# Performance work log

Hardware: AMD Instinct MI355X
Metric: run time of the kernel (lower is better)

Reference implementation:

```python
"""Hybrid decoder trunk: 4 layers of parallel head-group token mixing (Hymba-style) between a
macaron pair of half-step SwiGLU FFNs, then a final RMSNorm.

Per layer:
  x = x + 1/2 * SwiGLU_1(RMSNorm(x))
  h = RMSNorm(x); one combined input projection h @ W_in, whose columns are partitioned into
      A: sliding-window GQA (window 128) with per-head attention sinks, rotary q/k
      B: LongNet-style dilated sliding-window attention, (window, dilation) in
         {(128,1),(512,4),(2048,16)}, keys gathered by stride, branches combined per head by
         their softmax denominators, rotary q/k
      C: Griffin recurrent block: causal depthwise conv(4) -> RG-LRU, times GeLU gate branch
  x = x + concat(A, B, C) @ W_out
  x = x + 1/2 * SwiGLU_2(RMSNorm(x))
Inputs: x (BATCH, SEQ, D_MODEL) float32, positions (BATCH, SEQ) int32, per-layer stacked weights.
Output: (BATCH, SEQ, D_MODEL).
"""
import jax, jax.numpy as jnp
from jax import lax

D_MODEL = 1024
BATCH = 2
SEQ = 16384
DEPTH = 4

HEAD_DIM = 64
A_Q_HEADS = 4
A_KV_HEADS = 2
A_WINDOW = 128
B_HEADS = 6
B_BRANCHES = ((128, 1), (512, 4), (2048, 16))
C_WIDTH = 384
C_BLOCKS = 6
C_CONV = 4
C_EXP = 8.0
D_FF = 2816
BLOCK = 128
ROPE_THETA = 10000.0
EPS = 1e-6
SCALE = HEAD_DIM ** -0.5

A_WIDTH = A_Q_HEADS * HEAD_DIM
A_KV_WIDTH = A_KV_HEADS * HEAD_DIM
B_WIDTH = B_HEADS * HEAD_DIM
MIX_WIDTH = A_WIDTH + B_WIDTH + C_WIDTH
IN_SPLIT_SIZES = (A_WIDTH, A_KV_WIDTH, A_KV_WIDTH, B_WIDTH, B_WIDTH, B_WIDTH, C_WIDTH, C_WIDTH)
IN_COLS = A_WIDTH + 2 * A_KV_WIDTH + 3 * B_WIDTH + 2 * C_WIDTH


def rms_norm(x, g):
    xf = x.astype(jnp.float32)
    y = xf * lax.rsqrt(jnp.mean(xf * xf, axis=-1, keepdims=True) + EPS)
    return (y * g.astype(jnp.float32)).astype(x.dtype)


def swiglu(x, w_gate, w_up, w_down):
    return (jax.nn.silu(x @ w_gate) * (x @ w_up)) @ w_down


def rope_tables(positions):
    inv = 1.0 / (ROPE_THETA ** (jnp.arange(0, HEAD_DIM, 2, dtype=jnp.float32) / HEAD_DIM))
    ang = positions.astype(jnp.float32)[..., None] * inv
    return jnp.cos(ang), jnp.sin(ang)


def apply_rope(x, cos, sin):
    x1, x2 = jnp.split(x.astype(jnp.float32), 2, axis=-1)
    c = cos[:, :, None, :]
    s = sin[:, :, None, :]
    return jnp.concatenate([x1 * c - x2 * s, x2 * c + x1 * s], axis=-1).astype(x.dtype)


def banded_attention(q, k, v, max_dist):
    """Causal banded softmax attention in 128-query blocks.
    q: (N, G, L, hd); k, v: (N, L, hd). Key j is visible to query i iff 0 <= i - j <= max_dist.
    Returns normalised output (N, G, L, hd) and log-sum-exp of the scores (N, G, L) in float32."""
    n, g, L, hd = q.shape
    n_prev = -(-max_dist // BLOCK)
    nb = -(-L // BLOCK)
    Lp = nb * BLOCK
    qb = jnp.pad(q, ((0, 0), (0, 0), (0, Lp - L), (0, 0))).reshape(n, g, nb, BLOCK, hd)
    pad = ((0, 0), (n_prev * BLOCK, Lp - L), (0, 0))
    kp = jnp.pad(k, pad)
    vp = jnp.pad(v, pad)
    kb = jnp.concatenate([kp[:, j * BLOCK:j * BLOCK + Lp].reshape(n, nb, BLOCK, hd) for j in range(n_prev + 1)], axis=2)
    vb = jnp.concatenate([vp[:, j * BLOCK:j * BLOCK + Lp].reshape(n, nb, BLOCK, hd) for j in range(n_prev + 1)], axis=2)
    q_pos = jnp.arange(Lp).reshape(nb, BLOCK, 1)
    k_pos = (jnp.arange(nb)[:, None] * BLOCK + jnp.arange((n_prev + 1) * BLOCK)[None, :] - n_prev * BLOCK)[:, None, :]
    dist = q_pos - k_pos
    mask = (dist >= 0) & (dist <= max_dist) & (k_pos >= 0)
    s = jnp.einsum('ngbqd,nbkd->ngbqk', qb, kb).astype(jnp.float32) * SCALE
    s = jnp.where(mask, s, -jnp.inf)
    m = jnp.max(s, axis=-1, keepdims=True)
    p = jnp.exp(s - m)
    l = jnp.sum(p, axis=-1, keepdims=True)
    o = jnp.einsum('ngbqk,nbkd->ngbqd', p.astype(v.dtype), vb).astype(jnp.float32) / l
    lse = (m + jnp.log(l))[..., 0]
    o = o.reshape(n, g, Lp, hd)[:, :, :L].astype(v.dtype)
    lse = lse.reshape(n, g, Lp)[:, :, :L]
    return o, lse


def swa_sink_mixer(q, k, v, sinks):
    """Sliding-window GQA with per-head sink logits. q: (B,S,4,hd), k/v: (B,S,2,hd), sinks: (4,)."""
    b, s = q.shape[:2]
    g = A_Q_HEADS // A_KV_HEADS
    qh = q.reshape(b, s, A_KV_HEADS, g, HEAD_DIM).transpose(0, 2, 3, 1, 4).reshape(b * A_KV_HEADS, g, s, HEAD_DIM)
    kh = k.transpose(0, 2, 1, 3).reshape(b * A_KV_HEADS, s, HEAD_DIM)
    vh = v.transpose(0, 2, 1, 3).reshape(b * A_KV_HEADS, s, HEAD_DIM)
    o, lse = banded_attention(qh, kh, vh, A_WINDOW - 1)
    sink = jnp.tile(sinks.astype(jnp.float32).reshape(A_KV_HEADS, g), (b, 1))[:, :, None]
    o = o * jax.nn.sigmoid(lse - sink)[..., None].astype(o.dtype)
    return o.reshape(b, A_KV_HEADS, g, s, HEAD_DIM).transpose(0, 3, 1, 2, 4).reshape(b, s, A_WIDTH)


def dilated_mixer(q, k, v):
    """Mixture of dilated causal windows per head. q, k, v: (B, S, H, hd).
    Branch (w, d): query t attends t, t-d, ..., t-w, gathered by stride as the residue-class
    subsequence t mod d, then a banded window of w/d over it. Branches combined with weights
    proportional to their softmax denominators."""
    b, s, h, hd = q.shape
    outs, lses = [], []
    for window, d in B_BRANCHES:
        def gather(t):
            return t.reshape(b, s // d, d, h, hd).transpose(0, 3, 2, 1, 4).reshape(b * h * d, s // d, hd)
        o, lse = banded_attention(gather(q)[:, None], gather(k), gather(v), window // d)
        outs.append(o[:, 0].reshape(b, h, d, s // d, hd).transpose(0, 3, 2, 1, 4).reshape(b, s, h, hd))
        lses.append(lse[:, 0].reshape(b, h, d, s // d).transpose(0, 3, 2, 1).reshape(b, s, h))
    w = jax.nn.softmax(jnp.stack(lses, axis=-1), axis=-1)
    o = outs[0] * w[..., 0:1].astype(q.dtype)
    for i in range(1, len(B_BRANCHES)):
        o = o + outs[i] * w[..., i:i + 1].astype(q.dtype)
    return o.reshape(b, s, B_WIDTH)


def _lru_combine(left, right):
    a1, b1 = left
    a2, b2 = right
    return a1 * a2, a2 * b1 + b2


def rglru_mixer(xc, gate, conv_w, conv_b, w_r, b_r, w_i, b_i, lam, positions):
    """Griffin recurrent block. xc, gate: (B, S, C_WIDTH)."""
    b, s, c = xc.shape
    xp = jnp.pad(xc, ((0, 0), (C_CONV - 1, 0), (0, 0)))
    y = conv_b + conv_w[0] * xp[:, C_CONV - 1:C_CONV - 1 + s]
    for j in range(1, C_CONV):
        y = y + conv_w[j] * xp[:, C_CONV - 1 - j:C_CONV - 1 - j + s]
    yb = y.reshape(b, s, C_BLOCKS, c // C_BLOCKS)
    r = jax.nn.sigmoid(jnp.einsum('bshi,hij->bshj', yb, w_r) + b_r).reshape(b, s, c)
    ig = jax.nn.sigmoid(jnp.einsum('bshi,hij->bshj', yb, w_i) + b_i).reshape(b, s, c)
    log_a = -C_EXP * r.astype(jnp.float32) * jax.nn.softplus(-lam.astype(jnp.float32))
    reset = (positions == 0)[..., None]
    a = jnp.where(reset, 0.0, jnp.exp(log_a))
    mult = jnp.where(reset, 1.0, jnp.sqrt(-jnp.expm1(2.0 * log_a)))
    bx = mult * (ig * y).astype(jnp.float32)
    _, hs = lax.associative_scan(_lru_combine, (a, bx), axis=1)
    return (hs * jax.nn.gelu(gate.astype(jnp.float32))).astype(xc.dtype)


def _split_cols(proj):
    out, start = [], 0
    for size in IN_SPLIT_SIZES:
        out.append(proj[..., start:start + size])
        start += size
    return out


def setup_inputs(seed: int = 0) -> dict:
    key = jax.random.key(seed)
    ks = jax.random.split(key, 24)
    f32 = jnp.float32
    L = DEPTH
    nrm = lambda k, shape, scale: jax.random.normal(k, shape, f32) * scale
    a0 = jax.random.uniform(ks[14], (L, C_WIDTH), f32, minval=0.9, maxval=0.999)
    return {
        "x": jax.random.normal(ks[0], (BATCH, SEQ, D_MODEL), f32),
        "positions": jnp.broadcast_to(jnp.arange(SEQ, dtype=jnp.int32), (BATCH, SEQ)),
        "norm_ffn1": 1.0 + nrm(ks[1], (L, D_MODEL), 0.02),
        "ffn1_gate": nrm(ks[2], (L, D_MODEL, D_FF), D_MODEL ** -0.5),
        "ffn1_up": nrm(ks[3], (L, D_MODEL, D_FF), D_MODEL ** -0.5),
        "ffn1_down": nrm(ks[4], (L, D_FF, D_MODEL), D_FF ** -0.5),
        "norm_mix": 1.0 + nrm(ks[5], (L, D_MODEL), 0.02),
        "w_in": nrm(ks[6], (L, D_MODEL, IN_COLS), D_MODEL ** -0.5),
        "attn_sinks": nrm(ks[7], (L, A_Q_HEADS), 1.0),
        "conv_w": nrm(ks[8], (L, C_CONV, C_WIDTH), C_CONV ** -0.5),
        "conv_b": nrm(ks[9], (L, C_WIDTH), 0.01),
        "rg_w_r": nrm(ks[10], (L, C_BLOCKS, C_WIDTH // C_BLOCKS, C_WIDTH // C_BLOCKS), (C_WIDTH // C_BLOCKS) ** -0.5),
        "rg_b_r": nrm(ks[11], (L, C_BLOCKS, C_WIDTH // C_BLOCKS), 0.01),
        "rg_w_i": nrm(ks[12], (L, C_BLOCKS, C_WIDTH // C_BLOCKS, C_WIDTH // C_BLOCKS), (C_WIDTH // C_BLOCKS) ** -0.5),
        "rg_b_i": nrm(ks[13], (L, C_BLOCKS, C_WIDTH // C_BLOCKS), 0.01),
        "rg_lambda": jnp.log(a0) - jnp.log1p(-a0),
        "w_out": nrm(ks[15], (L, MIX_WIDTH, D_MODEL), MIX_WIDTH ** -0.5),
        "norm_ffn2": 1.0 + nrm(ks[16], (L, D_MODEL), 0.02),
        "ffn2_gate": nrm(ks[17], (L, D_MODEL, D_FF), D_MODEL ** -0.5),
        "ffn2_up": nrm(ks[18], (L, D_MODEL, D_FF), D_MODEL ** -0.5),
        "ffn2_down": nrm(ks[19], (L, D_FF, D_MODEL), D_FF ** -0.5),
        "norm_final": 1.0 + nrm(ks[20], (D_MODEL,), 0.02),
    }


def reference(x, positions, norm_ffn1, ffn1_gate, ffn1_up, ffn1_down, norm_mix, w_in, attn_sinks,
              conv_w, conv_b, rg_w_r, rg_b_r, rg_w_i, rg_b_i, rg_lambda, w_out,
              norm_ffn2, ffn2_gate, ffn2_up, ffn2_down, norm_final):
    b, s, _ = x.shape
    cos, sin = rope_tables(positions)
    for l in range(DEPTH):
        x = x + 0.5 * swiglu(rms_norm(x, norm_ffn1[l]), ffn1_gate[l], ffn1_up[l], ffn1_down[l])
        h = rms_norm(x, norm_mix[l])
        qa, ka, va, qb, kb, vb, xc, gc = _split_cols(h @ w_in[l])
        qa = apply_rope(qa.reshape(b, s, A_Q_HEADS, HEAD_DIM), cos, sin)
        ka = apply_rope(ka.reshape(b, s, A_KV_HEADS, HEAD_DIM), cos, sin)
        va = va.reshape(b, s, A_KV_HEADS, HEAD_DIM)
        out_a = swa_sink_mixer(qa, ka, va, attn_sinks[l])
        qb = apply_rope(qb.reshape(b, s, B_HEADS, HEAD_DIM), cos, sin)
        kb = apply_rope(kb.reshape(b, s, B_HEADS, HEAD_DIM), cos, sin)
        vb = vb.reshape(b, s, B_HEADS, HEAD_DIM)
        out_b = dilated_mixer(qb, kb, vb)
        out_c = rglru_mixer(xc, gc, conv_w[l], conv_b[l], rg_w_r[l], rg_b_r[l], rg_w_i[l], rg_b_i[l],
                            rg_lambda[l], positions)
        x = x + jnp.concatenate([out_a, out_b, out_c], axis=-1) @ w_out[l]
        x = x + 0.5 * swiglu(rms_norm(x, norm_ffn2[l]), ffn2_gate[l], ffn2_up[l], ffn2_down[l])
    return rms_norm(x, norm_final)
```

## Files before the change

kernel.hip:

```cpp
#include <hip/hip_runtime.h>
#include <hip/hip_cooperative_groups.h>
#include <cstdio>
#include <cstdint>
#include <cmath>
namespace cg = cooperative_groups;
namespace pg8 {
#define PG8_LAS __attribute__((address_space(3)))
typedef unsigned short bf16_t;
typedef short bf16x8 __attribute__((ext_vector_type(8)));
typedef float f32x4 __attribute__((ext_vector_type(4)));
typedef unsigned u32x4 __attribute__((ext_vector_type(4)));
constexpr int BM = 256, BK = 64, HALF = 128, HTB = HALF * BK * 2  , STAGE_BYTES = 8 * HTB, NXCD = 8, WGM = 8;

__host__ __device__ __forceinline__ int lds_byte(int r, int c) { const int st = (r >> 4) * 2 + (c >> 5), rr = r & 15, cc = c & 31, ob = rr * 64 + cc * 2; return st * 1024 + (ob ^ (((ob >> 9) & 1) << 5)); }
__host__ __device__ __forceinline__ void stage_rc(int b, int& R, int& C) { const int st = b / 1024, sb = b % 1024, swz = sb ^ (((sb >> 9) & 1) << 5); R = (st >> 1) * 16 + swz / 64; C = (st & 1) * 32 + (swz % 64) / 2; }
__host__ __device__ __forceinline__ int perm32(int rho) { const int n = rho >> 4, i = rho & 15; return 8 * (i >> 2) + 4 * n + (i & 3); }

struct Unit { int pm, pn; };
struct Gemm { const bf16_t* A; const bf16_t* Bt; int M, N, K; };

struct StaticOrder {
    int nM, nN, nwg, G, c;
    __host__ __device__ void init(int M, int N, int G_, int c_) { nM = M / BM; nN = N / BM; nwg = nM * nN; G = G_; c = c_; }
    __host__ __device__ bool next(int i, Unit& u) const {
        const long L = (long)i * G + c; if (L >= nwg) return false;
        int wgid = (int)L; { const int q = nwg / NXCD, r = nwg % NXCD, xcd = wgid % NXCD, off = wgid / NXCD; wgid = (xcd < r ? xcd * (q + 1) : r * (q + 1) + (xcd - r) * q) + off; }
        const int nig = WGM * nN, gid = wgid / nig, fm = gid * WGM, gsz = (nM - fm) < WGM ? (nM - fm) : WGM;
        u.pm = fm + ((wgid % nig) % gsz); u.pn = (wgid % nig) / gsz; return true;
    }
    __device__ __forceinline__ void a_ready(const Unit&) const {}
    __device__ __forceinline__ void done(const Unit&) const {}
};
}

constexpr int DM = 1024, BATCH = 2, SEQ = 16384, MTOK = BATCH * SEQ, DEPTH = 4, FF = 2816, NGU = 2 * FF, NIN = 2560, INC = 2432;
constexpr int PC_QA = 0, PC_KA = 256, PC_VA = 384, PC_QB = 512, PC_KB = 896, PC_VB = 1280, PC_XC = 1792, PC_GC = 2176;
constexpr int PP = 2696;
constexpr float EPS = 1e-6f;
constexpr float QSCALE = 0.125f * 1.4426950408889634f;

#define LAS __attribute__((address_space(3)))
typedef unsigned short bf16_t;
typedef short bf16x8 __attribute__((ext_vector_type(8)));
typedef short s16x4 __attribute__((ext_vector_type(4)));
typedef float f32x4 __attribute__((ext_vector_type(4)));
typedef float f32x2 __attribute__((ext_vector_type(2)));
typedef float f32x16 __attribute__((ext_vector_type(16)));
typedef unsigned u32x4 __attribute__((ext_vector_type(4)));
typedef unsigned u32x2 __attribute__((ext_vector_type(2)));
typedef __bf16 nbf16x2 __attribute__((ext_vector_type(2)));

__device__ __forceinline__ unsigned pk2(float lo, float hi) { f32x2 v = {lo, hi}; nbf16x2 r = __builtin_convertvector(v, nbf16x2); return __builtin_bit_cast(unsigned, r); }
__device__ __forceinline__ float bf2f(unsigned short h) { return __builtin_bit_cast(float, (unsigned)h << 16); }
__device__ __forceinline__ float bflo(unsigned w) { return __builtin_bit_cast(float, w << 16); }
__device__ __forceinline__ float bfhi(unsigned w) { return __builtin_bit_cast(float, w & 0xffff0000u); }
__device__ __forceinline__ float fast_rcp(float x) { return __builtin_amdgcn_rcpf(x); }
__device__ __forceinline__ float fast_exp2(float x) { return __builtin_amdgcn_exp2f(x); }
__device__ __forceinline__ float sigmoidf_(float x) { return fast_rcp(1.0f + __expf(-x)); }

__device__ __forceinline__ float ssq_row(const float* part, int row) {
    const f32x4* p = (const f32x4*)(part + (size_t)row * 16);
    const f32x4 a = p[0], b = p[1], c = p[2], d = p[3];
    return (((a[0] + a[1]) + (a[2] + a[3])) + ((b[0] + b[1]) + (b[2] + b[3]))) + (((c[0] + c[1]) + (c[2] + c[3])) + ((d[0] + d[1]) + (d[2] + d[3])));
}

namespace pg8 {
__device__ __forceinline__ void rstd8(const float* ssq, int row0, int fq, float (&rstd)[8]) {
    f32x4 q[8];
#pragma unroll
    for (int i = 0; i < 8; ++i) q[i] = *(const f32x4*)(ssq + (size_t)(row0 + (i >> 2) * HALF + (i & 3) * 16) * 16 + 4 * fq);
#pragma unroll
    for (int i = 0; i < 8; ++i) { float s = (q[i][0] + q[i][1]) + (q[i][2] + q[i][3]); s += __shfl_xor(s, 16); s += __shfl_xor(s, 32); rstd[i] = rsqrtf(s * (1.0f / DM) + EPS); }
}
struct EpiGateUp {
    static constexpr bool PERM = true, AFTER_DRAIN = false;
    const float* ssq; bf16_t* act;
    __device__ __forceinline__ void operator()(const f32x4 (&acc)[2][2][4][2], const Unit& u, int wr, int wc, int fr, int fq) const {
        float rstd[8]; rstd8(ssq, u.pm * BM + wr * 64 + fr, fq, rstd);
#pragma unroll
        for (int ai = 0; ai < 2; ++ai)
#pragma unroll
            for (int m = 0; m < 4; ++m) {
                const int row = u.pm * BM + ai * HALF + wr * 64 + m * 16 + fr;
                const float rs = rstd[ai * 4 + m];
                float a[8];
#pragma unroll
                for (int n = 0; n < 2; ++n) {
                    const f32x4 g = acc[ai][0][m][n] * rs, up = acc[ai][1][m][n] * rs;
#pragma unroll
                    for (int e = 0; e < 4; ++e) a[4 * n + e] = g[e] * fast_rcp(1.0f + __expf(-g[e])) * up[e];
// ... 17 lines not shown
        for (int i = 0; i < 8; ++i) {
            if (i + 2 < 8) {
#pragma unroll
                for (int bj = 0; bj < 2; ++bj) b[i + 2][bj] = *(const u32x4*)(p0 + (size_t)(((i + 2) >> 2) * HALF + ((i + 2) & 3) * 16) * DM + bj * HALF);
            }
            const int ai = i >> 2, m = i & 3;
            const int row = u.pm * BM + ai * HALF + wr * 64 + m * 16 + fr;
            float sq = 0.f;
#pragma unroll
            for (int bj = 0; bj < 2; ++bj) {
                const u32x4 bb = b[i][bj];
                const f32x4 a0 = acc[ai][bj][m][0] * scale, a1 = acc[ai][bj][m][1] * scale;
                const float o0 = bflo(bb.x) + a0[0], o1 = bfhi(bb.x) + a0[1], o2 = bflo(bb.y) + a0[2], o3 = bfhi(bb.y) + a0[3];
                const float o4 = bflo(bb.z) + a1[0], o5 = bfhi(bb.z) + a1[1], o6 = bflo(bb.w) + a1[2], o7 = bfhi(bb.w) + a1[3];
                sq += ((o0 * o0 + o1 * o1) + (o2 * o2 + o3 * o3)) + ((o4 * o4 + o5 * o5) + (o6 * o6 + o7 * o7));
                u32x4 w; w.x = pk2(o0, o1); w.y = pk2(o2, o3); w.z = pk2(o4, o5); w.w = pk2(o6, o7);
                *(u32x4*)(p0 + (size_t)(ai * HALF + m * 16) * DM + bj * HALF) = w;
            }
            sq += __shfl_xor(sq, 16); sq += __shfl_xor(sq, 32);
            if (fq == 0) ssq_out[(size_t)row * 16 + u.pn * 4 + wc] = sq;
            asm volatile("" ::: "memory");
        }
    }
};
struct EpiProj {
    static constexpr bool PERM = true, AFTER_DRAIN = false;
    const float* ssq; const float* cosT; const float* sinT; bf16_t* P;
    __device__ __forceinline__ void operator()(const f32x4 (&acc)[2][2][4][2], const Unit& u, int wr, int wc, int fr, int fq) const {
        const int row0 = u.pm * BM + wr * 64 + fr;
        float rstd[8]; rstd8(ssq, row0, fq, rstd);
        const int d1 = 16 * (wc & 1) + 4 * fq;
        const bool rope0 = (u.pn * BM + wc * 32 < PC_VA) || (u.pn * BM + wc * 32 >= PC_QB && u.pn * BM + wc * 32 < PC_VB);
        f32x4 c4[8], s4[8];
#pragma unroll
        for (int i = 0; i < 2; ++i) { const size_t to = (size_t)(row0 + (i >> 2) * HALF + (i & 3) * 16) * 32 + d1; c4[i] = *(const f32x4*)(cosT + to); s4[i] = *(const f32x4*)(sinT + to); }
#pragma unroll
        for (int i = 0; i < 8; ++i) {
            if (i + 2 < 8) { const size_t to = (size_t)(row0 + ((i + 2) >> 2) * HALF + ((i + 2) & 3) * 16) * 32 + d1; c4[i + 2] = *(const f32x4*)(cosT + to); s4[i + 2] = *(const f32x4*)(sinT + to); }
            const int ai = i >> 2, m = i & 3;
            const int row = row0 + ai * HALF + m * 16;
            const float rs = rstd[i];
#pragma unroll
            for (int bj = 0; bj < 2; ++bj) {
                const int cb = u.pn * BM + bj * HALF + wc * 32;
                f32x4 v0 = acc[ai][bj][m][0] * rs, v1 = acc[ai][bj][m][1] * rs;
                const bool rope = (cb < PC_VA) || (cb >= PC_QB && cb < PC_VB);
                const bool isq = (cb < PC_KA) || (cb >= PC_QB && cb < PC_KB);
                if (rope) {
                    const f32x4 o0 = v0 * c4[i] - v1 * s4[i], o1 = v1 * c4[i] + v0 * s4[i];
                    const float qs = isq ? QSCALE : 1.0f;
                    v0 = o0 * qs; v1 = o1 * qs;
                }
                u32x4 w; w.x = pk2(v0[0], v0[1]); w.y = pk2(v0[2], v0[3]); w.z = pk2(v1[0], v1[1]); w.w = pk2(v1[2], v1[3]);
                *(u32x4*)(P + (size_t)row * PP + cb + fq * 8) = w;
            }
            asm volatile("" ::: "memory");
        }
        (void)rope0;
    }
};
}
namespace pg8 {
template <class Epi, class Sched, bool ALIGN_EPI = false, bool SP2 = false>
__device__ __forceinline__ void gemm_phase(PG8_LAS unsigned char* lds, const Gemm g, const Sched& S, const Epi& E, int tid_in) {
    int tid_ = tid_in; asm volatile("" : "+v"(tid_));
    const int tid = tid_, wid = __builtin_amdgcn_readfirstlane(tid >> 6), lane = tid & 63, wr = wid >> 2, wc = wid & 3, fr = lane & 15, fq = lane >> 4;
    const int K = g.K, nt = K / BK;
    unsigned voffA[2], voffB[2];
#pragma unroll
    for (int i = 0; i < 2; ++i) { int R, C; stage_rc(tid * 16 + i * 8192, R, C); const int Rb = Epi::PERM ? ((R & ~31) + perm32(R & 31)) : R;
        voffA[i] = (unsigned)(R * K + C) * 2u; voffB[i] = (unsigned)(Rb * K + C) * 2u; }
    const size_t kstep = (size_t)(BK * 2);
    const size_t hstep = (size_t)HALF * K * 2;
    const size_t tstep = 2 * hstep;
    const unsigned ldsw = (unsigned)wid * 1024u;
    const int aoff = lds_byte(wr * 64 + fr, fq * 8), boff = lds_byte(wc * 32 + fr, fq * 8);
#define PG8_SA(b, h) (((b) * 2 + (h)) * HTB)
#define PG8_SB(b, h) ((4 + (b) * 2 + (h)) * HTB)
#define PG8_STAGE(bufoff, gbase, voff) do { _Pragma("unroll") for (int _i = 0; _i < 2; ++_i) \
        __builtin_amdgcn_global_load_lds((const unsigned*)((const char*)(gbase) + (voff)[_i]), (PG8_LAS unsigned*)(lds + (bufoff) + ldsw + _i * 8192), 16, 0, 0); } while (0)
#define PG8_LDA(dst, b, h) do { _Pragma("unroll") for (int m = 0; m < 4; ++m) _Pragma("unroll") for (int k = 0; k < 2; ++k) dst[m][k] = *(const PG8_LAS bf16x8*)(lds + PG8_SA(b, h) + aoff + m * 2048 + k * 1024); } while (0)
#define PG8_LDB(dst, b, h) do { _Pragma("unroll") for (int n = 0; n < 2; ++n) _Pragma("unroll") for (int k = 0; k < 2; ++k) dst[n][k] = *(const PG8_LAS bf16x8*)(lds + PG8_SB(b, h) + boff + n * 2048 + k * 1024); } while (0)
#define PG8_MMA(ai, bj, At, Bt) do { __builtin_amdgcn_s_setprio(1); _Pragma("unroll") for (int m = 0; m < 4; ++m) _Pragma("unroll") for (int n = 0; n < 2; ++n) _Pragma("unroll") for (int k = 0; k < 2; ++k) \
        acc[ai][bj][m][n] = __builtin_amdgcn_mfma_f32_16x16x32_bf16(Bt[n][k], At[m][k], acc[ai][bj][m][n], 0, 0, 0); __builtin_amdgcn_s_setprio(0); } while (0)
#define PG8_WAIT_V(n) asm volatile("s_waitcnt vmcnt(" #n ")" ::: "memory")
#define PG8_WAIT_L(n) asm volatile("s_waitcnt lgkmcnt(" #n ")" ::: "memory")
#define PG8_BAR __builtin_amdgcn_s_barrier()
#define PG8_SCHED __builtin_amdgcn_sched_barrier(0)
    Unit cur, nxt; int ui = 0;
    if (!S.next(0, cur)) return;
    f32x4 acc[2][2][4][2];
#pragma unroll
    for (int a = 0; a < 2; ++a)
#pragma unroll
        for (int b = 0; b < 2; ++b)
#pragma unroll
            for (int m = 0; m < 4; ++m)
#pragma unroll
                for (int n = 0; n < 2; ++n) acc[a][b][m][n] = (f32x4){0.f, 0.f, 0.f, 0.f};
    bf16x8 At[4][2], B0[2][2], B1[2][2];
    const char* cA = (const char*)g.A + (size_t)cur.pm * tstep; const char* cB = (const char*)g.Bt + (size_t)cur.pn * tstep;
    S.a_ready(cur);
    if constexpr (SP2) {
        PG8_STAGE(PG8_SB(0, 0), cB, voffB); PG8_STAGE(PG8_SB(0, 1), cB + hstep, voffB); PG8_STAGE(PG8_SA(0, 0), cA, voffA); PG8_STAGE(PG8_SA(0, 1), cA + hstep, voffA);
        if (wr == 1) PG8_BAR;
        PG8_WAIT_V(2); PG8_BAR;
        PG8_STAGE(PG8_SB(1, 0), cB + kstep, voffB); PG8_STAGE(PG8_SA(1, 0), cA + kstep, voffA); PG8_STAGE(PG8_SB(1, 1), cB + hstep + kstep, voffB);
// ... 114 lines not shown
}
template <int MODE>
__device__ __forceinline__ void attn_finish(const f32x16& O0, const f32x16& O1, float m2, float lsum, int tok, int ocol, int hidx, int kh, const AttnOut& AO) {
    const float l = lsum + __shfl_xor(lsum, 32);
    const float lse = (m2 + __log2f(l)) * 0.6931471805599453f;
    const float rl = fast_rcp(l);
    if (MODE == 0) {
        const float gate = fast_rcp(1.0f + __expf(AO.sink - lse)) * rl;
        bf16_t* op = AO.mix + (size_t)tok * DM + ocol;
        u32x2 w0[4], w1[4];
#pragma unroll
        for (int g = 0; g < 4; ++g) {
            w0[g].x = pk2(O0[4 * g] * gate, O0[4 * g + 1] * gate); w0[g].y = pk2(O0[4 * g + 2] * gate, O0[4 * g + 3] * gate);
            w1[g].x = pk2(O1[4 * g] * gate, O1[4 * g + 1] * gate); w1[g].y = pk2(O1[4 * g + 2] * gate, O1[4 * g + 3] * gate);
        }
        store_row16(op, w0, kh); store_row16(op + 32, w1, kh);
    } else if (MODE == 1) {
        bf16_t* op = AO.po + (size_t)tok * 384 + hidx * 64;
        u32x2 w0[4], w1[4];
#pragma unroll
        for (int g = 0; g < 4; ++g) {
            w0[g].x = pk2(O0[4 * g] * rl, O0[4 * g + 1] * rl); w0[g].y = pk2(O0[4 * g + 2] * rl, O0[4 * g + 3] * rl);
            w1[g].x = pk2(O1[4 * g] * rl, O1[4 * g + 1] * rl); w1[g].y = pk2(O1[4 * g + 2] * rl, O1[4 * g + 3] * rl);
        }
        store_row16(op, w0, kh); store_row16(op + 32, w1, kh);
        if (kh == 0) AO.lse[(size_t)tok * 6 + hidx] = lse;
    } else {
        const float l4 = AO.lse4[(size_t)tok * 6 + hidx], l16 = AO.lse16[(size_t)tok * 6 + hidx];
        const float mxl = fmaxf(lse, fmaxf(l4, l16));
        float w1 = __expf(lse - mxl), w4 = __expf(l4 - mxl), w16 = __expf(l16 - mxl);
        const float rs = fast_rcp(w1 + w4 + w16);
        w1 *= rs * rl; w4 *= rs; w16 *= rs;
        const bf16_t* p4 = AO.po4 + (size_t)tok * 384 + hidx * 64 + 4 * kh;
        const bf16_t* p16 = AO.po16 + (size_t)tok * 384 + hidx * 64 + 4 * kh;
        bf16_t* op = AO.mix + (size_t)tok * DM + ocol;
        u32x2 wq[2][4];
#pragma unroll
        for (int g = 0; g < 4; ++g) {
#pragma unroll
            for (int mt = 0; mt < 2; ++mt) {
                const u32x2 a = *(const u32x2*)(p4 + 32 * mt + 8 * g), b = *(const u32x2*)(p16 + 32 * mt + 8 * g);
                float o[4];
#pragma unroll
                for (int e = 0; e < 4; ++e) o[e] = (mt ? O1[4 * g + e] : O0[4 * g + e]) * w1;
                o[0] += bflo(a.x) * w4 + bflo(b.x) * w16; o[1] += bfhi(a.x) * w4 + bfhi(b.x) * w16;
                o[2] += bflo(a.y) * w4 + bflo(b.y) * w16; o[3] += bfhi(a.y) * w4 + bfhi(b.y) * w16;
                wq[mt][g].x = pk2(o[0], o[1]); wq[mt][g].y = pk2(o[2], o[3]);
            }
        }
        store_row16(op, wq[0], kh); store_row16(op + 32, wq[1], kh);
    }
}

struct AttnGeom { int tokb, dil, u0, qcol, kcol, vcol, ocol, hidx, maxd, mode; float sink; bf16_t* po; float* lse; };
constexpr int KV_ROWS = 384, VIMG_OFF = KV_ROWS * VROW;

__device__ __forceinline__ void kv_fetch(const bf16_t* __restrict__ P, const AttnGeom& G, int tid, bf16x8 (&kv)[12], bf16x8 (&qn)[4], int wave, int lane) {
    const int piece = tid & 7, rb = tid >> 3;
#pragma unroll
    for (int i = 0; i < 12; ++i) {
        const int row = rb + 64 * (i % 6), u = G.u0 - 128 + row;
        if (u >= 0) kv[i] = *(const bf16x8*)(P + (size_t)(G.tokb + G.dil * u) * PP + (i < 6 ? G.kcol : G.vcol) + 8 * piece);
    }
    const bf16_t* qp = P + (size_t)(G.tokb + G.dil * (G.u0 + 32 * wave + (lane & 31))) * PP + G.qcol + 8 * (lane >> 5);
#pragma unroll
    for (int ks = 0; ks < 4; ++ks) qn[ks] = *(const bf16x8*)(qp + 16 * ks);
}
__device__ __forceinline__ void kv_store(LAS unsigned char* lds, int tid, const bf16x8 (&kv)[12]) {
    const int piece = tid & 7, rb = tid >> 3;
#pragma unroll
    for (int i = 0; i < 12; ++i) *(LAS bf16x8*)(lds + (i < 6 ? 0 : VIMG_OFF) + (rb + 64 * (i % 6)) * VROW + 16 * piece) = kv[i];
}

__device__ __forceinline__ void attn_wave(LAS unsigned char* lds, const AttnGeom& G, const bf16x8 (&qf)[4], int wave, int lane, const AttnOut& AO0) {
    const int r = lane & 31, kh = lane >> 5;
    const int u0w = G.u0 + 32 * wave;
    f32x16 O0, O1;
#pragma unroll
    for (int j = 0; j < 16; ++j) { O0[j] = 0.f; O1[j] = 0.f; }
    float m2 = -INFINITY, lsum = 0.f;
    const int trlane = ((4 * kh + ((lane & 15) >> 2)) * VROW + 32 * ((lane >> 4) & 1) + 8 * (lane & 3));
    for (int kt = (u0w >= 128 ? 0 : (128 - u0w) >> 5); kt < 5; ++kt) {
        const int ks0 = u0w - 128 + 32 * kt, lrow0 = 32 * wave + 32 * kt;
        bf16x8 kf[4];
        { const LAS unsigned char* kp = lds + (lrow0 + r) * VROW + 16 * kh;
#pragma unroll
          for (int ks = 0; ks < 4; ++ks) kf[ks] = *(const LAS bf16x8*)(kp + 32 * ks); }
        f32x16 S;
#pragma unroll
        for (int j = 0; j < 16; ++j) S[j] = 0.f;
        __builtin_amdgcn_s_setprio(1);
#pragma unroll
        for (int ks = 0; ks < 4; ++ks) S = MFMA32(kf[ks], qf[ks], S);
        __builtin_amdgcn_s_setprio(0);
        if (kt == 0 || kt == 4) {
            const int uq = u0w + r;
#pragma unroll
            for (int j = 0; j < 16; ++j) { const int diff = uq - (ks0 + crow(j, kh)); if (diff < 0 || diff > G.maxd) S[j] = -INFINITY; }
        }
        float mx = S[0];
#pragma unroll
        for (int j = 1; j < 16; ++j) mx = fmaxf(mx, S[j]);
        mx = fmaxf(mx, __shfl_xor(mx, 32));
        const float mnew = fmaxf(m2, mx);
        const float msafe = (mnew == -INFINITY) ? 0.f : mnew;
        const float alpha = fast_exp2(m2 - msafe);
        m2 = mnew;
        float ps = 0.f;
#pragma unroll
        for (int j = 0; j < 16; ++j) { S[j] = fast_exp2(S[j] - msafe); ps += S[j]; }
        lsum = lsum * alpha + ps;
#pragma unroll
        for (int j = 0; j < 16; ++j) { O0[j] *= alpha; O1[j] *= alpha; }
        bf16x8 pf[2];
#pragma unroll
        for (int s = 0; s < 2; ++s) { u32x4 w; w.x = pk2(S[8 * s], S[8 * s + 1]); w.y = pk2(S[8 * s + 2], S[8 * s + 3]); w.z = pk2(S[8 * s + 4], S[8 * s + 5]); w.w = pk2(S[8 * s + 6], S[8 * s + 7]); pf[s] = __builtin_bit_cast(bf16x8, w); }
        LAS s16x4* vt = (LAS s16x4*)(lds + VIMG_OFF + lrow0 * VROW + trlane);
#define TRR(BYTES) __builtin_amdgcn_ds_read_tr16_b64_v4i16(vt + (BYTES) / 8)
        const bf16x8 v00 = __builtin_shufflevector(TRR(0), TRR(1152), 0, 1, 2, 3, 4, 5, 6, 7), v01 = __builtin_shufflevector(TRR(2304), TRR(3456), 0, 1, 2, 3, 4, 5, 6, 7);
        const bf16x8 v10 = __builtin_shufflevector(TRR(64), TRR(1216), 0, 1, 2, 3, 4, 5, 6, 7), v11 = __builtin_shufflevector(TRR(2368), TRR(3520), 0, 1, 2, 3, 4, 5, 6, 7);
#undef TRR
        __builtin_amdgcn_s_setprio(1);
        O0 = MFMA32(v00, pf[0], O0); O0 = MFMA32(v01, pf[1], O0);
        O1 = MFMA32(v10, pf[0], O1); O1 = MFMA32(v11, pf[1], O1);
        __builtin_amdgcn_s_setprio(0);
    }
    AttnOut AO = AO0; AO.sink = G.sink; AO.po = G.po; AO.lse = G.lse;
    const int tok = G.tokb + G.dil * (u0w + r);
    if (G.mode == 0) attn_finish<0>(O0, O1, m2, lsum, tok, G.ocol, G.hidx, kh, AO);
    else if (G.mode == 1) attn_finish<1>(O0, O1, m2, lsum, tok, G.ocol, G.hidx, kh, AO);
    else attn_finish<2>(O0, O1, m2, lsum, tok, G.ocol, G.hidx, kh, AO);
}

struct RgParams { const bf16_t* P; const int* pos; const float* conv_w; const float* conv_b; const bf16_t* wrT; const bf16_t* wiT; const float* b_r; const float* b_i; const float* lam; float* agg; bf16_t* mix; };

template <bool FINAL>
__device__ __forceinline__ void rglru_item(const RgParams& R, int sc, int h, int nt, int lane, LAS unsigned char* yimg) {
    const int r = lane & 31, kh = lane >> 5;
    const int tok_sc = sc * 128, bstart = (sc >> 7) * 128;
    const int ncol = 32 * nt + r, cg = 64 * h + ncol;
    const float br = R.b_r[cg], bi = R.b_i[cg], sp8l = -8.0f * 1.4426950408889634f * log1pf(expf(-R.lam[cg]));
    float carry = 0.f, atot = 1.f;
    if (FINAL) {
        const float* ag = R.agg + (size_t)cg * 2; int s = bstart;
        for (; s + 8 <= sc; s += 8) {
            f32x2 ab[8];
#pragma unroll
            for (int i = 0; i < 8; ++i) ab[i] = *(const f32x2*)(ag + (size_t)(s + i) * 768);
#pragma unroll
            for (int i = 0; i < 8; ++i) carry = ab[i].x * carry + ab[i].y;
        }
        for (; s < sc; ++s) { const f32x2 ab = *(const f32x2*)(ag + (size_t)s * 768); carry = ab.x * carry + ab.y; }
    }
    const int cc = 64 * h + lane;
    const float cw0 = R.conv_w[cc], cw1 = R.conv_w[384 + cc], cw2 = R.conv_w[768 + cc], cw3 = R.conv_w[1152 + cc], cb = R.conv_b[cc];
    unsigned short xr[32];
    const unsigned goff = (unsigned)(4 * kh * PP + ncol);
    float xm1 = 0.f, xm2 = 0.f, xm3 = 0.f;
    { const bf16_t* xp = R.P + (size_t)tok_sc * PP + PC_XC + 64 * h;
      if ((tok_sc & (SEQ - 1)) != 0) { xm1 = bf2f((xp - 1 * PP)[lane]); xm2 = bf2f((xp - 2 * PP)[lane]); xm3 = bf2f((xp - 3 * PP)[lane]); }
#pragma unroll
      for (int t = 0; t < 32; ++t) xr[t] = (xp + (size_t)t * PP)[lane]; }
    for (int mt = 0; mt < 4; ++mt) {
        const int t0 = tok_sc + 32 * mt;
        bf16x8 yf[4];
        {
#pragma unroll
          for (int t = 0; t < 32; ++t) {
              const float x0 = bf2f(xr[t]);
              const float y = cb + cw0 * x0 + cw1 * xm1 + cw2 * xm2 + cw3 * xm3;
              *(LAS bf16_t*)(yimg + t * VROW + 2 * lane) = (bf16_t)(pk2(y, 0.f) & 0xffffu);
              xm3 = xm2; xm2 = xm1; xm1 = x0;
          }
          if (mt < 3) { const bf16_t* xp = R.P + (size_t)(t0 + 32) * PP + PC_XC + 64 * h;
#pragma unroll
              for (int t = 0; t < 32; ++t) xr[t] = (xp + (size_t)t * PP)[lane]; }
#pragma unroll
          for (int ks = 0; ks < 4; ++ks) yf[ks] = *(const LAS bf16x8*)(yimg + r * VROW + 32 * ks + 16 * kh);
        }
        unsigned short graw[16];
        if (FINAL) {
#pragma unroll
            for (int j = 0; j < 16; ++j) graw[j] = (R.P + (size_t)(t0 + (j & 3) + 8 * (j >> 2)) * PP + PC_GC + 64 * h)[goff];
        }
        unsigned rmask = 0u;
#pragma unroll
        for (int g = 0; g < 4; ++g) { const int4 p4 = *(const int4*)(R.pos + t0 + 8 * g + 4 * kh);
            rmask |= (p4.x == 0 ? 1u : 0u) << (4 * g); rmask |= (p4.y == 0 ? 1u : 0u) << (4 * g + 1); rmask |= (p4.z == 0 ? 1u : 0u) << (4 * g + 2); rmask |= (p4.w == 0 ? 1u : 0u) << (4 * g + 3); }
        f32x16 ra, ia, ya;
#pragma unroll
        for (int j = 0; j < 16; ++j) { ra[j] = 0.f; ia[j] = 0.f; ya[j] = 0.f; }
        int ncl = ncol; asm volatile("" : "+v"(ncl));
#pragma unroll
        for (int ks = 0; ks < 4; ++ks) {
            const size_t wo = ((size_t)h * 64 + ncl) * 64 + 16 * ks + 8 * kh;
            const bf16x8 wrf = *(const bf16x8*)(R.wrT + wo), wif = *(const bf16x8*)(R.wiT + wo);
            bf16x8 idf;
#pragma unroll
            for (int i = 0; i < 8; ++i) idf[i] = (16 * ks + 8 * kh + i == ncl) ? (short)0x3f80 : (short)0;
            ra = MFMA32(yf[ks], wrf, ra); ia = MFMA32(yf[ks], wif, ia); ya = MFMA32(yf[ks], idf, ya);
        }
        float av[16], bv[16];
#pragma unroll
        for (int j = 0; j < 16; ++j) {
            const float rr = sigmoidf_(ra[j] + br), ii = sigmoidf_(ia[j] + bi);
            const float a_ = fast_exp2(sp8l * rr);
            float a = a_, mult = __builtin_amdgcn_sqrtf(1.0f - a_ * a_);
            if ((rmask >> j) & 1u) { a = 0.f; mult = 1.f; }
            av[j] = a; bv[j] = mult * ii * ya[j];
        }
        float sa[4], sb[4], pa[4], pb[4];
#pragma unroll
        for (int g = 0; g < 4; ++g) {
            sa[g] = (av[4 * g] * av[4 * g + 1]) * (av[4 * g + 2] * av[4 * g + 3]);
            sb[g] = ((bv[4 * g] * av[4 * g + 1] + bv[4 * g + 1]) * av[4 * g + 2] + bv[4 * g + 2]) * av[4 * g + 3] + bv[4 * g + 3];
            pa[g] = __shfl_xor(sa[g], 32); pb[g] = __shfl_xor(sb[g], 32);
        }
        float c = carry, cin[4], apr = 1.f;
#pragma unroll
        for (int g = 0; g < 4; ++g) {
            const float a0 = kh ? pa[g] : sa[g], b0 = kh ? pb[g] : sb[g], a1 = kh ? sa[g] : pa[g], b1 = kh ? sb[g] : pb[g];
            const float ce = c; c = a0 * c + b0;
            const float co = c; c = a1 * c + b1;
            cin[g] = kh ? co : ce; apr *= a0 * a1;
        }
        carry = c; atot *= apr;
        if (FINAL) {
#pragma unroll
            for (int g = 0; g < 4; ++g) {
                float hp = cin[g];
#pragma unroll
                for (int e = 0; e < 4; ++e) {
                    const int j = 4 * g + e, tok = t0 + crow(j, kh);
                    hp = av[j] * hp + bv[j];
                    const float gt = bf2f(graw[j]);
                    const float z = 0.7978845608028654f * (gt + 0.044715f * gt * gt * gt);
// ... 118 lines not shown
    const int gt = blockIdx.x * 512 + tid, NGT = G * 512;
    { const int* positions = (const int*)ap->in[1]; float* cosT = (float*)(ws + WS_ROPE); float* sinT = cosT + (size_t)MTOK * 32;
      for (int i = gt; i < MTOK * 32; i += NGT) {
          const int tok = i >> 5, k = i & 31;
          const float ang = (float)positions[tok] * INV_TAB[k];
          float c, s; sincos_d((double)ang, c, s);
          cosT[i] = c; sinT[i] = s;
      } }
    { float* SSQ = (float*)(ws + WS_SSQ);
      const float* x_in = IN_F(0); bf16_t* XB = (bf16_t*)(ws + WS_XB);
      for (int m = gw; m < MTOK; m += NGW) {
          const f32x4* xr = (const f32x4*)(x_in + (size_t)m * DM) + lane; float s = 0.f;
          unsigned long long* o8 = (unsigned long long*)(XB + (size_t)m * DM) + lane;
#pragma unroll
          for (int j = 0; j < 4; ++j) { const f32x4 v = xr[64 * j]; s += (v.x * v.x + v.y * v.y) + (v.z * v.z + v.w * v.w);
              o8[64 * j] = (unsigned long long)pk2(v.x, v.y) | ((unsigned long long)pk2(v.z, v.w) << 32); }
          s = wave_sum(s);
          if (lane < 16) SSQ[(size_t)m * 16 + lane] = lane == 0 ? s : 0.f;
      } }
    { bf16_t* RGW = (bf16_t*)(ws + WS_RGW); const float* wr = IN_F(11); const float* wi = IN_F(13);
      for (int i = gt; i < DEPTH * 2 * 6 * 4096; i += NGT) {
          const int ii = i & 63, j = (i >> 6) & 63, h = (i >> 12) % 6, gl = i / (6 * 4096), g = gl & 1, l = gl >> 1;
          const size_t so = ((size_t)(l * 6 + h) * 64 + ii) * 64 + j;
          const float v = g ? wi[so] : wr[so];
          RGW[i] = (bf16_t)(pk2(v, 0.f) & 0xffffu);
      } }
}

template <int SUB>
__device__ __forceinline__ void mixer_rg(LAS unsigned char* lds, int l, int wave0) {
    KArgs ap = kargs(); const int tid = fresh_tid(wave0), lane = tid & 63, wave = __builtin_amdgcn_readfirstlane(tid >> 6);
    unsigned char* ws = ap->ws; const int gw = blockIdx.x * 8 + wave, NGW = gridDim.x * 8;
    bf16_t* RGW = (bf16_t*)(ws + WS_RGW);
    RgParams RP{(const bf16_t*)(ws + WS_ACT), (const int*)ap->in[1], IN_F(9) + (size_t)l * 4 * 384, IN_F(10) + l * 384,
                RGW + (size_t)(l * 2 + 0) * 6 * 4096, RGW + (size_t)(l * 2 + 1) * 6 * 4096,
                IN_F(12) + l * 384, IN_F(14) + l * 384, IN_F(15) + l * 384, (float*)(ws + WS_AGG), (bf16_t*)(ws + WS_MIX)};
    LAS unsigned char* yimg = lds + wave * 8192;
    constexpr int N_RG = 256 * 12;
    for (int it = gw; it < N_RG; it += NGW) rglru_item<SUB == 1>(RP, it / 12, (it % 12) >> 1, it & 1, lane, yimg);
}
template <int SUB>
__device__ __forceinline__ void mixer_attn(LAS unsigned char* lds, int l, int wave0) {
    KArgs ap = kargs(); const int tid = fresh_tid(wave0), lane = tid & 63, wave = __builtin_amdgcn_readfirstlane(tid >> 6);
    unsigned char* ws = ap->ws; const int G = gridDim.x;
    const bf16_t* PB = (const bf16_t*)(ws + WS_ACT);
    unsigned char* obp = (unsigned char*)ap->out;
    AttnOut AO{(bf16_t*)(ws + WS_MIX), nullptr, nullptr, (const bf16_t*)(obp + OB_PO4), (const bf16_t*)(obp + OB_PO16), (const float*)(obp + OB_LSE4), (const float*)(obp + OB_LSE16), 0.f};
    const float* sinks = IN_F(8) + l * 4;
    auto geom = [&](int j) -> AttnGeom {
        AttnGeom g; g.sink = 0.f; g.po = nullptr; g.lse = nullptr; g.ocol = 0;
        if (SUB == 0) {
            const int br = j / 768, rr = j % 768, dil = br ? 16 : 4, nblk = SEQ / dil / 256;
            const int qb = rr % nblk, rho = (rr / nblk) % dil, bh = rr / (nblk * dil), h = bh % 6, b = bh / 6;
            g.tokb = b * SEQ + rho; g.dil = dil; g.u0 = qb * 256; g.qcol = PC_QB + 64 * h; g.kcol = PC_KB + 64 * h; g.vcol = PC_VB + 64 * h; g.hidx = h; g.maxd = 128; g.mode = 1;
            g.po = (bf16_t*)(obp + (br ? OB_PO16 : OB_PO4)); g.lse = (float*)(obp + (br ? OB_LSE16 : OB_LSE4));
        } else if (j < 512) {
            const int qb = j % 64, bhq = j / 64, hq = bhq % 4, b = bhq / 4, kv = hq >> 1;
            g.tokb = b * SEQ; g.dil = 1; g.u0 = qb * 256; g.qcol = PC_QA + 64 * hq; g.kcol = PC_KA + 64 * kv; g.vcol = PC_VA + 64 * kv; g.ocol = 64 * hq; g.hidx = hq; g.maxd = 127; g.mode = 0;
            g.sink = sinks[hq];
        } else {
            const int rr = j - 512, qb = rr % 64, bh = rr / 64, h = bh % 6, b = bh / 6;
            g.tokb = b * SEQ; g.dil = 1; g.u0 = qb * 256; g.qcol = PC_QB + 64 * h; g.kcol = PC_KB + 64 * h; g.vcol = PC_VB + 64 * h; g.ocol = 256 + 64 * h; g.hidx = h; g.maxd = 128; g.mode = 2;
        }
        return g;
    };
    constexpr int N_ATT = SUB == 0 ? 1536 : 1280;
    asm volatile("s_waitcnt lgkmcnt(0)" ::: "memory"); __builtin_amdgcn_s_barrier();
    int j = blockIdx.x; asm volatile("" : "+s"(j));
    if (j < N_ATT) {
        bf16x8 kv[12], qn[4];
        AttnGeom g = geom(j);
        kv_fetch(PB, g, tid, kv, qn, wave, lane);
        for (;;) {
            kv_store(lds, tid, kv);
            bf16x8 qf[4];
#pragma unroll
            for (int i = 0; i < 4; ++i) qf[i] = qn[i];
            asm volatile("s_waitcnt lgkmcnt(0)" ::: "memory"); __builtin_amdgcn_s_barrier(); asm volatile("" ::: "memory");
            const int jn = j + G; const bool more = jn < N_ATT;
            AttnGeom gn = g;
            if (more) { gn = geom(jn); kv_fetch(PB, gn, tid, kv, qn, wave, lane); }
            attn_wave(lds, g, qf, wave, lane, AO);
            asm volatile("" ::: "memory"); __builtin_amdgcn_s_barrier(); asm volatile("" ::: "memory");
            if (!more) break;
            g = gn; j = jn;
        }
    }
}
template <int SUB>
__device__ __forceinline__ void mixer_stage(LAS unsigned char* lds, int l, int wave0) { mixer_rg<SUB>(lds, l, wave0); mixer_attn<SUB>(lds, l, wave0); }

#define XB_TMO      128
#define XB_XCNT(j)  (256  + 64 * (j))
#define XB_XSUB(j)  (1280 + 64 * (j))
#define XB_XGEN(j)  (2304 + 64 * (j))
#define XB_TOP      3328
#define XB_TOPGEN   3392
#define XCD_BAR_WORDS 3456
#define XB_SPIN_CAP (1u << 18)

__device__ __forceinline__ unsigned xb_ld(unsigned* p)              { return __hip_atomic_load(p, __ATOMIC_RELAXED, __HIP_MEMORY_SCOPE_AGENT); }
__device__ __forceinline__ unsigned xb_add(unsigned* p, unsigned v) { return __hip_atomic_fetch_add(p, v, __ATOMIC_RELAXED, __HIP_MEMORY_SCOPE_AGENT); }
__device__ __forceinline__ unsigned xb_xcc_id() { return (unsigned)__builtin_amdgcn_s_getreg((3 << 11) | 20) & 0xFu; }
#define XB_SPIN(cond, bar) do { unsigned _sp = 0; while (cond) { __builtin_amdgcn_s_sleep(1); \
    if ((++_sp & 255u) == 0u) { if (xb_ld(&(bar)[XB_TMO])) break; if (_sp > XB_SPIN_CAP) { atomicAdd(&(bar)[XB_TMO], 1u); break; } } } } while (0)

struct XcdBarrier {
    unsigned* bar; unsigned x; bool lead;
    volatile LAS unsigned* st;
};

__device__ __forceinline__ XcdBarrier xcd_barrier_post(unsigned* bar, volatile LAS unsigned* st, bool lead) {
    XcdBarrier b; b.bar = bar; b.x = xb_xcc_id(); b.st = st; b.lead = lead;
    if (lead) (void)xb_add(&bar[XB_XCNT(b.x)], 1u);
    return b;
// ... 102 lines not shown
```

Measured before the change: 6.324 ms.

## Store projection output in per-head planar layout with dilation-friendly token permutation

Replaces the row-major projection buffer (stride PP per token) with a planar layout of 64-column groups per head, each holding all tokens contiguously. For B-branch q/k/v the token index is permuted (s&15)*SEQ/16 + s>>4 so that stride-4 and stride-16 dilated gathers hit nearby addresses. Every producer and consumer (GEMM epilogue, attention fetch, RG-LRU conv and gate loads) is updated to the new addressing. It also drops the s_setprio calls around the attention MFMAs. The stride-1 B-branch attention now also reads permuted tokens, so its loads become scattered in exchange.

```diff
diff --git a/kernel.hip b/kernel.hip
--- a/kernel.hip
+++ b/kernel.hip
@@ -35,7 +35,8 @@
 
 constexpr int DM = 1024, BATCH = 2, SEQ = 16384, MTOK = BATCH * SEQ, DEPTH = 4, FF = 2816, NGU = 2 * FF, NIN = 2560, INC = 2432;
 constexpr int PC_QA = 0, PC_KA = 256, PC_VA = 384, PC_QB = 512, PC_KB = 896, PC_VB = 1280, PC_XC = 1792, PC_GC = 2176;
-constexpr int PP = 2696;
+__device__ __forceinline__ size_t p_pos(bool perm, int tokabs) { const int s = tokabs & (SEQ - 1); return perm ? (size_t)((tokabs - s) + (s & 15) * (SEQ / 16) + (s >> 4)) : (size_t)tokabs; }
+__device__ __forceinline__ size_t p_off(int g, bool perm, int tokabs) { return ((size_t)g * MTOK + p_pos(perm, tokabs)) * 64; }
 constexpr float EPS = 1e-6f;
 constexpr float QSCALE = 0.125f * 1.4426950408889634f;
 
@@ -159,7 +160,7 @@
                     v0 = o0 * qs; v1 = o1 * qs;
                 }
                 u32x4 w; w.x = pk2(v0[0], v0[1]); w.y = pk2(v0[2], v0[3]); w.z = pk2(v1[0], v1[1]); w.w = pk2(v1[2], v1[3]);
-                *(u32x4*)(P + (size_t)row * PP + cb + fq * 8) = w;
+                *(u32x4*)(P + p_off(cb >> 6, cb >= PC_QB && cb < 1664, row) + (cb & 63) + fq * 8) = w;
             }
             asm volatile("" ::: "memory");
         }
@@ -380,7 +381,7 @@
     }
 }
 
-struct AttnGeom { int tokb, dil, u0, qcol, kcol, vcol, ocol, hidx, maxd, mode; float sink; bf16_t* po; float* lse; };
+struct AttnGeom { int tokb, dil, u0, qcol, kcol, vcol, ocol, hidx, maxd, mode; bool perm; float sink; bf16_t* po; float* lse; };
 constexpr int KV_ROWS = 384, VIMG_OFF = KV_ROWS * VROW;
 
 __device__ __forceinline__ void kv_fetch(const bf16_t* __restrict__ P, const AttnGeom& G, int tid, bf16x8 (&kv)[12], bf16x8 (&qn)[4], int wave, int lane) {
@@ -388,9 +389,9 @@
 #pragma unroll
     for (int i = 0; i < 12; ++i) {
         const int row = rb + 64 * (i % 6), u = G.u0 - 128 + row;
-        if (u >= 0) kv[i] = *(const bf16x8*)(P + (size_t)(G.tokb + G.dil * u) * PP + (i < 6 ? G.kcol : G.vcol) + 8 * piece);
-    }
-    const bf16_t* qp = P + (size_t)(G.tokb + G.dil * (G.u0 + 32 * wave + (lane & 31))) * PP + G.qcol + 8 * (lane >> 5);
+        if (u >= 0) kv[i] = *(const bf16x8*)(P + p_off((i < 6 ? G.kcol : G.vcol) >> 6, G.perm, G.tokb + G.dil * u) + 8 * piece);
+    }
+    const bf16_t* qp = P + p_off(G.qcol >> 6, G.perm, G.tokb + G.dil * (G.u0 + 32 * wave + (lane & 31))) + 8 * (lane >> 5);
 #pragma unroll
     for (int ks = 0; ks < 4; ++ks) qn[ks] = *(const bf16x8*)(qp + 16 * ks);
 }
@@ -417,10 +418,8 @@
         f32x16 S;
 #pragma unroll
         for (int j = 0; j < 16; ++j) S[j] = 0.f;
-        __builtin_amdgcn_s_setprio(1);
 #pragma unroll
         for (int ks = 0; ks < 4; ++ks) S = MFMA32(kf[ks], qf[ks], S);
-        __builtin_amdgcn_s_setprio(0);
         if (kt == 0 || kt == 4) {
             const int uq = u0w + r;
 #pragma unroll
@@ -448,10 +447,8 @@
         const bf16x8 v00 = __builtin_shufflevector(TRR(0), TRR(1152), 0, 1, 2, 3, 4, 5, 6, 7), v01 = __builtin_shufflevector(TRR(2304), TRR(3456), 0, 1, 2, 3, 4, 5, 6, 7);
         const bf16x8 v10 = __builtin_shufflevector(TRR(64), TRR(1216), 0, 1, 2, 3, 4, 5, 6, 7), v11 = __builtin_shufflevector(TRR(2368), TRR(3520), 0, 1, 2, 3, 4, 5, 6, 7);
 #undef TRR
-        __builtin_amdgcn_s_setprio(1);
         O0 = MFMA32(v00, pf[0], O0); O0 = MFMA32(v01, pf[1], O0);
         O1 = MFMA32(v10, pf[0], O1); O1 = MFMA32(v11, pf[1], O1);
-        __builtin_amdgcn_s_setprio(0);
     }
     AttnOut AO = AO0; AO.sink = G.sink; AO.po = G.po; AO.lse = G.lse;
     const int tok = G.tokb + G.dil * (u0w + r);
@@ -483,12 +480,12 @@
     const int cc = 64 * h + lane;
     const float cw0 = R.conv_w[cc], cw1 = R.conv_w[384 + cc], cw2 = R.conv_w[768 + cc], cw3 = R.conv_w[1152 + cc], cb = R.conv_b[cc];
     unsigned short xr[32];
-    const unsigned goff = (unsigned)(4 * kh * PP + ncol);
+    const unsigned goff = (unsigned)(4 * kh * 64 + ncol);
     float xm1 = 0.f, xm2 = 0.f, xm3 = 0.f;
-    { const bf16_t* xp = R.P + (size_t)tok_sc * PP + PC_XC + 64 * h;
-      if ((tok_sc & (SEQ - 1)) != 0) { xm1 = bf2f((xp - 1 * PP)[lane]); xm2 = bf2f((xp - 2 * PP)[lane]); xm3 = bf2f((xp - 3 * PP)[lane]); }
-#pragma unroll
-      for (int t = 0; t < 32; ++t) xr[t] = (xp + (size_t)t * PP)[lane]; }
+    { const bf16_t* xp = R.P + p_off(PC_XC / 64 + h, false, tok_sc);
+      if ((tok_sc & (SEQ - 1)) != 0) { xm1 = bf2f((xp - 1 * 64)[lane]); xm2 = bf2f((xp - 2 * 64)[lane]); xm3 = bf2f((xp - 3 * 64)[lane]); }
+#pragma unroll
+      for (int t = 0; t < 32; ++t) xr[t] = (xp + (size_t)t * 64)[lane]; }
     for (int mt = 0; mt < 4; ++mt) {
         const int t0 = tok_sc + 32 * mt;
         bf16x8 yf[4];
@@ -500,16 +497,16 @@
               *(LAS bf16_t*)(yimg + t * VROW + 2 * lane) = (bf16_t)(pk2(y, 0.f) & 0xffffu);
               xm3 = xm2; xm2 = xm1; xm1 = x0;
           }
-          if (mt < 3) { const bf16_t* xp = R.P + (size_t)(t0 + 32) * PP + PC_XC + 64 * h;
-#pragma unroll
-              for (int t = 0; t < 32; ++t) xr[t] = (xp + (size_t)t * PP)[lane]; }
+          if (mt < 3) { const bf16_t* xp = R.P + p_off(PC_XC / 64 + h, false, t0 + 32);
+#pragma unroll
+              for (int t = 0; t < 32; ++t) xr[t] = (xp + (size_t)t * 64)[lane]; }
 #pragma unroll
           for (int ks = 0; ks < 4; ++ks) yf[ks] = *(const LAS bf16x8*)(yimg + r * VROW + 32 * ks + 16 * kh);
         }
         unsigned short graw[16];
         if (FINAL) {
 #pragma unroll
-            for (int j = 0; j < 16; ++j) graw[j] = (R.P + (size_t)(t0 + (j & 3) + 8 * (j >> 2)) * PP + PC_GC + 64 * h)[goff];
+            for (int j = 0; j < 16; ++j) graw[j] = (R.P + p_off(PC_GC / 64 + h, false, t0 + (j & 3) + 8 * (j >> 2)))[goff];
         }
         unsigned rmask = 0u;
 #pragma unroll
@@ -734,15 +731,15 @@
         if (SUB == 0) {
             const int br = j / 768, rr = j % 768, dil = br ? 16 : 4, nblk = SEQ / dil / 256;
             const int qb = rr % nblk, rho = (rr / nblk) % dil, bh = rr / (nblk * dil), h = bh % 6, b = bh / 6;
-            g.tokb = b * SEQ + rho; g.dil = dil; g.u0 = qb * 256; g.qcol = PC_QB + 64 * h; g.kcol = PC_KB + 64 * h; g.vcol = PC_VB + 64 * h; g.hidx = h; g.maxd = 128; g.mode = 1;
+            g.tokb = b * SEQ + rho; g.dil = dil; g.u0 = qb * 256; g.qcol = PC_QB + 64 * h; g.kcol = PC_KB + 64 * h; g.vcol = PC_VB + 64 * h; g.hidx = h; g.maxd = 128; g.mode = 1; g.perm = true;
             g.po = (bf16_t*)(obp + (br ? OB_PO16 : OB_PO4)); g.lse = (float*)(obp + (br ? OB_LSE16 : OB_LSE4));
         } else if (j < 512) {
             const int qb = j % 64, bhq = j / 64, hq = bhq % 4, b = bhq / 4, kv = hq >> 1;
-            g.tokb = b * SEQ; g.dil = 1; g.u0 = qb * 256; g.qcol = PC_QA + 64 * hq; g.kcol = PC_KA + 64 * kv; g.vcol = PC_VA + 64 * kv; g.ocol = 64 * hq; g.hidx = hq; g.maxd = 127; g.mode = 0;
+            g.tokb = b * SEQ; g.dil = 1; g.u0 = qb * 256; g.qcol = PC_QA + 64 * hq; g.kcol = PC_KA + 64 * kv; g.vcol = PC_VA + 64 * kv; g.ocol = 64 * hq; g.hidx = hq; g.maxd = 127; g.mode = 0; g.perm = false;
             g.sink = sinks[hq];
         } else {
             const int rr = j - 512, qb = rr % 64, bh = rr / 64, h = bh % 6, b = bh / 6;
-            g.tokb = b * SEQ; g.dil = 1; g.u0 = qb * 256; g.qcol = PC_QB + 64 * h; g.kcol = PC_KB + 64 * h; g.vcol = PC_VB + 64 * h; g.ocol = 256 + 64 * h; g.hidx = h; g.maxd = 128; g.mode = 2;
+            g.tokb = b * SEQ; g.dil = 1; g.u0 = qb * 256; g.qcol = PC_QB + 64 * h; g.kcol = PC_KB + 64 * h; g.vcol = PC_VB + 64 * h; g.ocol = 256 + 64 * h; g.hidx = h; g.maxd = 128; g.mode = 2; g.perm = true;
         }
         return g;
     };
```

Result: no change. 6.277 ms (-0.7%).
